# Kernel tuning notes

Hardware: AMD Instinct MI355X
Metric: run time of the kernel (lower is better)

## Reference

```python
"""Two-layer interleaved hybrid streaming-encoder trunk.

Layer i uses token mixer (i mod 2): even layers = forgetting attention (FoX),
odd layers = HGRN2 gated linear recurrence with state expansion. Each mixer
branch is widened Mamba-style: its single combined input projection also
yields a SiLU gate path of the branch width that multiplies the branch output
before the output projection, so each layer is one mixer sub-layer. Sandwich
RMSNorm (pre + post) around each sub-layer; afterwards a per-layer input
embedding p[i] (projected 256 -> D_MODEL) is multiplied by a sigmoid gate of
the residual stream and added.

Inputs:  x (BATCH, SEQ, D_MODEL) float32, p (DEPTH, BATCH, SEQ, 256) float32,
         plus learned parameters.
Output:  (BATCH, SEQ, D_MODEL)
"""
import jax, jax.numpy as jnp
from jax import lax
import numpy as np

D_MODEL = 2048
BATCH = 4
SEQ = 8192
DEPTH = 2

CHUNK = 64
Q_BLOCK = 128
PLE_DIM = 256
HEAD_DIM = 128
N_HEADS_FOX = D_MODEL // HEAD_DIM
EXPAND = 128
N_HEADS_HG = D_MODEL // EXPAND
HG_V_DIM = D_MODEL // N_HEADS_HG
EPS = 1e-6
NEG = -1e30


def rms_norm(x, g):
    xf = x.astype(jnp.float32)
    y = xf * lax.rsqrt(jnp.mean(xf * xf, axis=-1, keepdims=True) + EPS)
    return (y * g.astype(jnp.float32)).astype(x.dtype)


def fox_mixer(xn, w_in, b_f, g_q, g_k, w_out):
    """Forgetting attention, per-frame causal, swept over 128-query blocks."""
    B, S, D = xn.shape
    H, Dh = N_HEADS_FOX, HEAD_DIM
    proj = xn @ w_in
    q, k, v, z, f_logit = jnp.split(proj, [D, 2 * D, 3 * D, 4 * D], axis=-1)
    q = rms_norm(q.reshape(B, S, H, Dh), g_q).transpose(0, 2, 1, 3)
    k = rms_norm(k.reshape(B, S, H, Dh), g_k).transpose(0, 2, 1, 3)
    v = v.reshape(B, S, H, Dh).transpose(0, 2, 1, 3)
    log_f = jax.nn.log_sigmoid((f_logit + b_f).astype(jnp.float32))
    c = jnp.cumsum(log_f, axis=1).transpose(0, 2, 1)
    nb = S // Q_BLOCK
    q_blocks = q.reshape(B, H, nb, Q_BLOCK, Dh).transpose(2, 0, 1, 3, 4)
    c_blocks = c.reshape(B, H, nb, Q_BLOCK).transpose(2, 0, 1, 3)
    kpos = jnp.arange(S)
    scale = 1.0 / np.sqrt(Dh).astype(np.float32)

    def attend(args):
        qb, cqb, bid = args
        qpos = bid * Q_BLOCK + jnp.arange(Q_BLOCK)
        s = jnp.einsum('bhqd,bhkd->bhqk', qb, k).astype(jnp.float32) * scale
        s = s + (cqb[..., :, None] - c[:, :, None, :])
        mask = kpos[None, :] <= qpos[:, None]
        s = jnp.where(mask, s, NEG)
        prob = jax.nn.softmax(s, axis=-1)
        return jnp.einsum('bhqk,bhkd->bhqd', prob.astype(v.dtype), v).astype(v.dtype)

    o = lax.map(attend, (q_blocks, c_blocks, jnp.arange(nb)))
    o = o.transpose(1, 0, 3, 2, 4).reshape(B, S, D)
    return (o * jax.nn.silu(z)) @ w_out


def hgrn2_mixer(xn, w_in, lb, g_o, w_out):
    """HGRN2: S_t = diag(f_t) S_{t-1} + (1-f_t) i_t^T, o_t = S_t^T q_t, chunkwise."""
    B, S, D = xn.shape
    H, dk, dv = N_HEADS_HG, EXPAND, HG_V_DIM
    nc = S // CHUNK
    proj = xn @ w_in
    q, f_logit, i_in, z = jnp.split(proj, 4, axis=-1)
    q = jax.nn.silu(q.astype(jnp.float32))
    forget = lb + (1.0 - lb) * jax.nn.sigmoid(f_logit.astype(jnp.float32))
    k = 1.0 - forget
    g = jnp.log(forget)

    def to_chunks(t, hd):
        return t.reshape(B, nc, CHUNK, H, hd).transpose(1, 0, 3, 2, 4)

    qc, kc, gc = to_chunks(q, dk), to_chunks(k, dk), to_chunks(g, dk)
    vc = to_chunks(i_in.astype(jnp.float32), dv)
    causal = jnp.tril(jnp.ones((CHUNK, CHUNK), dtype=bool))

    def step(state, inp):
        qq, kk, vv, gg = inp
        b = jnp.cumsum(gg, axis=2)
        inter = jnp.einsum('bhtd,bhdv->bhtv', qq * jnp.exp(b), state)
        diff = b[:, :, :, None, :] - b[:, :, None, :, :]
        decay = jnp.exp(jnp.where(causal[:, :, None], diff, -jnp.inf))
        att = jnp.einsum('bhtd,bhsd,bhtsd->bhts', qq, kk, decay)
        intra = jnp.einsum('bhts,bhsv->bhtv', att, vv)
        b_last = b[:, :, -1:, :]
        new_state = jnp.exp(b_last[:, :, 0, :])[..., None] * state + jnp.einsum(
            'bhsd,bhsv->bhdv', kk * jnp.exp(b_last - b), vv)
        return new_state, inter + intra

    s0 = jnp.zeros((B, H, dk, dv), jnp.float32)
    _, o = lax.scan(step, s0, (qc, kc, vc, gc))
    o = o.transpose(1, 0, 3, 2, 4).reshape(B, S, H, dv)
    o = rms_norm(o, g_o).reshape(B, S, D).astype(xn.dtype)
    return (o * jax.nn.silu(z)) @ w_out


def setup_inputs(seed: int = 0) -> dict:
    key = jax.random.key(seed)
    ks = jax.random.split(key, 16)
    D, H = D_MODEL, N_HEADS_FOX
    n_fox = (DEPTH + 1) // 2
    n_hg = DEPTH // 2
    nrm = lambda k, shape, fan: jax.random.normal(k, shape, jnp.float32) * fan ** -0.5
    gain = lambda k, shape: 1.0 + 0.05 * jax.random.normal(k, shape, jnp.float32)
    return {
        "x": jax.random.normal(ks[0], (BATCH, SEQ, D), jnp.float32),
        "p": jax.random.normal(ks[1], (DEPTH, BATCH, SEQ, PLE_DIM), jnp.float32),
        "w_in_fox": nrm(ks[2], (n_fox, D, 4 * D + H), D),
        "b_f_fox": jax.random.uniform(ks[3], (n_fox, H), jnp.float32, 1.0, 4.0),
        "g_q_fox": gain(ks[4], (n_fox, HEAD_DIM)),
        "g_k_fox": gain(ks[5], (n_fox, HEAD_DIM)),
        "w_out_fox": nrm(ks[6], (n_fox, D, D), D),
        "w_in_hg": nrm(ks[7], (n_hg, D, 4 * D), D),
        "lb_logits": 0.1 * jax.random.normal(ks[8], (DEPTH, D), jnp.float32),
        "g_o_hg": gain(ks[9], (n_hg, HG_V_DIM)),
        "w_out_hg": nrm(ks[10], (n_hg, D, D), D),
        "pre_norm": gain(ks[11], (DEPTH, D)),
        "post_norm": gain(ks[12], (DEPTH, D)),
        "w_pe": nrm(ks[13], (DEPTH, PLE_DIM, D), PLE_DIM),
        "w_pg": nrm(ks[14], (DEPTH, D, D), D),
    }


def reference(x, p, w_in_fox, b_f_fox, g_q_fox, g_k_fox, w_out_fox, w_in_hg,
              lb_logits, g_o_hg, w_out_hg, pre_norm, post_norm, w_pe, w_pg):
    gam = jax.nn.softmax(lb_logits.astype(jnp.float32), axis=0)
    lower_bounds = jnp.cumsum(gam, axis=0) - gam[0:1]
    h = x
    for i in range(DEPTH):
        xn = rms_norm(h, pre_norm[i])
        if i % 2 == 0:
            j = i // 2
            y = fox_mixer(xn, w_in_fox[j], b_f_fox[j], g_q_fox[j], g_k_fox[j], w_out_fox[j])
        else:
            j = i // 2
            y = hgrn2_mixer(xn, w_in_hg[j], lower_bounds[i], g_o_hg[j], w_out_hg[j])
        h = h + rms_norm(y, post_norm[i])
        pe = p[i].astype(h.dtype) @ w_pe[i]
        h = h + pe * jax.nn.sigmoid(h @ w_pg[i])
    return h
```

## Files before the change

### kernel.hip

```cpp
#include <hip/hip_runtime.h>
#include <hip/hip_bf16.h>
#include <hip/hip_cooperative_groups.h>
#include <cstdio>
#include <cstdint>
namespace cg = cooperative_groups;

typedef __bf16 bf16x2_t __attribute__((ext_vector_type(2)));
typedef float f32x2_t __attribute__((ext_vector_type(2)));
__device__ __forceinline__ unsigned cvtpk_s(float lo, float hi) { f32x2_t v = {lo, hi}; bf16x2_t b = __builtin_convertvector(v, bf16x2_t); return __builtin_bit_cast(unsigned, b); }
__device__ __forceinline__ float bf_lo(unsigned w) { return __uint_as_float(w << 16); }
__device__ __forceinline__ float bf_hi(unsigned w) { return __uint_as_float(w & 0xffff0000u); }
__device__ __forceinline__ float sigmoidf_(float x) { return __builtin_amdgcn_rcpf(1.0f + __expf(-x)); }
__device__ __forceinline__ float siluf_(float x) { return x * __builtin_amdgcn_rcpf(1.0f + __expf(-x)); }

__device__ __forceinline__ int fresh_tid(int wave_s) { int l; asm volatile("v_mbcnt_lo_u32_b32 %0, -1, 0\n\tv_mbcnt_hi_u32_b32 %0, -1, %0" : "=v"(l)); return wave_s * 64 + l; }

namespace pg8 {
#define PG8_LAS __attribute__((address_space(3)))
typedef unsigned short bf16_t;
typedef short bf16x8 __attribute__((ext_vector_type(8)));
typedef float f32x4 __attribute__((ext_vector_type(4)));
typedef unsigned u32x4 __attribute__((ext_vector_type(4)));
constexpr int BM = 256, BK = 64, HALF = 128, HTB = HALF * BK * 2  , STAGE_BYTES = 8 * HTB, NXCD = 8, WGM = 8;

// ... 100 lines not shown
                    s += (a[0] * a[0] + a[1] * a[1]) + (a[2] * a[2] + a[3] * a[3]) + (b[0] * b[0] + b[1] * b[1]) + (b[2] * b[2] + b[3] * b[3]);
                    *(u32x4*)(Y + (size_t)row * 2048 + col0 + bj * HALF) = pack8bf(a, b); }
                s += __shfl_xor(s, 16); s += __shfl_xor(s, 32);
                if (fq == 0) ss[(size_t)row * 32 + u.pn * 4 + wc] = s; asm volatile("" ::: "memory"); }
    }
};
struct EpiPlain {
    static constexpr bool PERM = true, AFTER_DRAIN = false;
    bf16_t* Y;
    __device__ __forceinline__ void operator()(const f32x4 (&acc)[2][2][4][2], const Unit& u, int wr, int wc, int fr, int fq) const {
        const int row0 = u.pm * BM + wr * 64 + fr, col0 = u.pn * BM + wc * 32 + 8 * fq;
#pragma unroll
        for (int ai = 0; ai < 2; ++ai)
#pragma unroll
            for (int m = 0; m < 4; ++m) { const int row = row0 + ai * HALF + m * 16;
#pragma unroll
                for (int bj = 0; bj < 2; ++bj) *(u32x4*)(Y + (size_t)row * 2048 + col0 + bj * HALF) = pack8bf(acc[ai][bj][m][0], acc[ai][bj][m][1]); }
    }
};
struct EpiPG {
    static constexpr bool PERM = true, AFTER_DRAIN = false;
    const float* R; float* H; const bf16_t* Y; const float* rstdY; const float* gpost; const bf16_t* PE; bf16_t* HB; float* ss;
    __device__ __forceinline__ void operator()(const f32x4 (&acc)[2][2][4][2], const Unit& u, int wr, int wc, int fr, int fq) const {
        const int row0 = u.pm * BM + wr * 64 + fr, col0 = u.pn * BM + wc * 32 + 8 * fq;
        float rs[2][4]; f32x4 g[2][2];
#pragma unroll
        for (int ai = 0; ai < 2; ++ai)
#pragma unroll
            for (int m = 0; m < 4; ++m) rs[ai][m] = rstdY[row0 + ai * HALF + m * 16];
#pragma unroll
        for (int bj = 0; bj < 2; ++bj) { g[bj][0] = *(const f32x4*)(gpost + col0 + bj * HALF); g[bj][1] = *(const f32x4*)(gpost + col0 + bj * HALF + 4); }
#pragma unroll
        for (int ai = 0; ai < 2; ++ai)
#pragma unroll
            for (int m = 0; m < 4; ++m) { const int row = row0 + ai * HALF + m * 16; const float r = rs[ai][m]; float s = 0.f;
#pragma unroll
                for (int bj = 0; bj < 2; ++bj) { const size_t idx = (size_t)row * 2048 + col0 + bj * HALF;
                    const f32x4 r0 = *(const f32x4*)(R + idx), r1 = *(const f32x4*)(R + idx + 4); const u32x4 yv = *(const u32x4*)(Y + idx), pe = *(const u32x4*)(PE + idx);
                    const f32x4 y0 = {bf_lo(yv.x), bf_hi(yv.x), bf_lo(yv.y), bf_hi(yv.y)}, y1 = {bf_lo(yv.z), bf_hi(yv.z), bf_lo(yv.w), bf_hi(yv.w)};
                    const f32x4 h0 = r0 + y0 * r * g[bj][0], h1 = r1 + y1 * r * g[bj][1];
                    const f32x4 a = acc[ai][bj][m][0], b = acc[ai][bj][m][1];
                    f32x4 o0, o1;
                    o0[0] = h0[0] + bf_lo(pe.x) * sigmoidf_(a[0]); o0[1] = h0[1] + bf_hi(pe.x) * sigmoidf_(a[1]); o0[2] = h0[2] + bf_lo(pe.y) * sigmoidf_(a[2]); o0[3] = h0[3] + bf_hi(pe.y) * sigmoidf_(a[3]);
                    o1[0] = h1[0] + bf_lo(pe.z) * sigmoidf_(b[0]); o1[1] = h1[1] + bf_hi(pe.z) * sigmoidf_(b[1]); o1[2] = h1[2] + bf_lo(pe.w) * sigmoidf_(b[2]); o1[3] = h1[3] + bf_hi(pe.w) * sigmoidf_(b[3]);
                    *(f32x4*)(H + idx) = o0; *(f32x4*)(H + idx + 4) = o1;
                    if (HB) { *(u32x4*)(HB + idx) = pack8bf(o0, o1);
                        s += (o0[0] * o0[0] + o0[1] * o0[1]) + (o0[2] * o0[2] + o0[3] * o0[3]) + (o1[0] * o1[0] + o1[1] * o1[1]) + (o1[2] * o1[2] + o1[3] * o1[3]); } }
                if (HB) { s += __shfl_xor(s, 16); s += __shfl_xor(s, 32); if (fq == 0) ss[(size_t)row * 32 + u.pn * 4 + wc] = s; }
                asm volatile("" ::: "memory"); }
    }
};
struct EpiHgIn {
    static constexpr bool PERM = true, AFTER_DRAIN = false;
    bf16_t *SQ; size_t buf_stride; float* G; const float* rstd; const float* lbl;
    __device__ __forceinline__ void operator()(const f32x4 (&acc)[2][2][4][2], const Unit& u, int wr, int wc, int fr, int fq) const {
        const int sec = u.pn >> 3, row0 = u.pm * BM + wr * 64 + fr, col0 = (u.pn & 7) * BM + wc * 32 + 8 * fq;
        float rs[2][4];
#pragma unroll
        for (int ai = 0; ai < 2; ++ai)
#pragma unroll
            for (int m = 0; m < 4; ++m) rs[ai][m] = rstd[row0 + ai * HALF + m * 16];
        if (sec == 1) {
            float lb[2][8];
#pragma unroll
            for (int bj = 0; bj < 2; ++bj)
#pragma unroll
                for (int j = 0; j < 8; ++j) { const int c = col0 + bj * HALF + j; lb[bj][j] = 1.0f / (1.0f + __expf(lbl[c] - lbl[2048 + c])); }
#pragma unroll
            for (int ai = 0; ai < 2; ++ai)
#pragma unroll
                for (int m = 0; m < 4; ++m) { const int row = row0 + ai * HALF + m * 16; const float r = rs[ai][m];
#pragma unroll
                    for (int bj = 0; bj < 2; ++bj) { f32x4 o0, o1;
#pragma unroll
                        for (int j = 0; j < 4; ++j) { o0[j] = lb[bj][j] + (1.f - lb[bj][j]) * sigmoidf_(acc[ai][bj][m][0][j] * r); o1[j] = lb[bj][4 + j] + (1.f - lb[bj][4 + j]) * sigmoidf_(acc[ai][bj][m][1][j] * r); }
                        float* gp = G + (size_t)row * 2048 + col0 + bj * HALF; *(f32x4*)gp = o0; *(f32x4*)(gp + 4) = o1; }
                    asm volatile("" ::: "memory"); }
        } else {
            bf16_t* base = SQ + (size_t)(sec ? sec + 1 : 0) * buf_stride;
#pragma unroll
            for (int ai = 0; ai < 2; ++ai)
#pragma unroll
                for (int m = 0; m < 4; ++m) { const int row = row0 + ai * HALF + m * 16; const float r = rs[ai][m];
#pragma unroll
                    for (int bj = 0; bj < 2; ++bj) { f32x4 a = acc[ai][bj][m][0] * r, b = acc[ai][bj][m][1] * r;
                        if (sec != 2) { a = silu4(a); b = silu4(b); }
                        *(u32x4*)(base + (size_t)row * 2048 + col0 + bj * HALF) = pack8bf(a, b); }
                    asm volatile("" ::: "memory"); }
        }
    }
};

template <class Epi, class Sched, bool ALIGN_EPI = false, bool SP2 = false>
__device__ __forceinline__ void gemm_phase(PG8_LAS unsigned char* lds, const Gemm g, const Sched& S, const Epi& E, int wave_s) {
    const int tid = fresh_tid(wave_s), wid = __builtin_amdgcn_readfirstlane(tid >> 6), lane = tid & 63, wr = wid >> 2, wc = wid & 3, fr = lane & 15, fq = lane >> 4;
    const int K = g.K, nt = K / BK;
    unsigned voffA[2], voffB[2];
#pragma unroll
    for (int i = 0; i < 2; ++i) { int R, C; stage_rc(tid * 16 + i * 8192, R, C); const int Rb = Epi::PERM ? ((R & ~31) + perm32(R & 31)) : R;
        voffA[i] = (unsigned)(R * K + C) * 2u; voffB[i] = (unsigned)(Rb * K + C) * 2u; }
    const size_t kstep = (size_t)(BK * 2);
    const size_t hstep = (size_t)HALF * K * 2;
    const size_t tstep = 2 * hstep;
    const unsigned ldsw = (unsigned)wid * 1024u;
    const int aoff = lds_byte(wr * 64 + fr, fq * 8), boff = lds_byte(wc * 32 + fr, fq * 8);
#define PG8_SA(b, h) (((b) * 2 + (h)) * HTB)
#define PG8_SB(b, h) ((4 + (b) * 2 + (h)) * HTB)
#define PG8_STAGE(bufoff, gbase, voff) do { _Pragma("unroll") for (int _i = 0; _i < 2; ++_i) \
        __builtin_amdgcn_global_load_lds((const unsigned*)((const char*)(gbase) + (voff)[_i]), (PG8_LAS unsigned*)(lds + (bufoff) + ldsw + _i * 8192), 16, 0, 0); } while (0)
#define PG8_LDA(dst, b, h) do { _Pragma("unroll") for (int m = 0; m < 4; ++m) _Pragma("unroll") for (int k = 0; k < 2; ++k) dst[m][k] = *(const PG8_LAS bf16x8*)(lds + PG8_SA(b, h) + aoff + m * 2048 + k * 1024); } while (0)
#define PG8_LDB(dst, b, h) do { _Pragma("unroll") for (int n = 0; n < 2; ++n) _Pragma("unroll") for (int k = 0; k < 2; ++k) dst[n][k] = *(const PG8_LAS bf16x8*)(lds + PG8_SB(b, h) + boff + n * 2048 + k * 1024); } while (0)
#define PG8_MMA(ai, bj, At, Bt) do { __builtin_amdgcn_s_setprio(1); _Pragma("unroll") for (int m = 0; m < 4; ++m) _Pragma("unroll") for (int n = 0; n < 2; ++n) _Pragma("unroll") for (int k = 0; k < 2; ++k) \
        acc[ai][bj][m][n] = __builtin_amdgcn_mfma_f32_16x16x32_bf16(Bt[n][k], At[m][k], acc[ai][bj][m][n], 0, 0, 0); __builtin_amdgcn_s_setprio(0); } while (0)
#define PG8_WAIT_V(n) asm volatile("s_waitcnt vmcnt(" #n ")" ::: "memory")
#define PG8_WAIT_L(n) asm volatile("s_waitcnt lgkmcnt(" #n ")" ::: "memory")
#define PG8_BAR __builtin_amdgcn_s_barrier()
#define PG8_SCHED __builtin_amdgcn_sched_barrier(0)
    Unit cur, nxt; int ui = 0;
    if (!S.next(0, cur)) return;
    f32x4 acc[2][2][4][2];
#pragma unroll
    for (int a = 0; a < 2; ++a)
#pragma unroll
        for (int b = 0; b < 2; ++b)
#pragma unroll
            for (int m = 0; m < 4; ++m)
#pragma unroll
                for (int n = 0; n < 2; ++n) acc[a][b][m][n] = (f32x4){0.f, 0.f, 0.f, 0.f};
    bf16x8 At[4][2], B0[2][2], B1[2][2];
// ... 484 lines not shown
#else
#define PH_BEGIN_1 {
#define PH_END_1 }
#endif
#if (REP >> 2) & 1
#define PH_BEGIN_2 PH_LOOP_
#define PH_END_2 PH_LOOPEND_
#else
#define PH_BEGIN_2 {
#define PH_END_2 }
#endif
#if (REP >> 3) & 1
#define PH_BEGIN_3 PH_LOOP_
#define PH_END_3 PH_LOOPEND_
#else
#define PH_BEGIN_3 {
#define PH_END_3 }
#endif
#if (REP >> 4) & 1
#define PH_BEGIN_4 PH_LOOP_
#define PH_END_4 PH_LOOPEND_
#else
#define PH_BEGIN_4 {
#define PH_END_4 }
#endif
#if (REP >> 5) & 1
#define PH_BEGIN_5 PH_LOOP_
#define PH_END_5 PH_LOOPEND_
#else
#define PH_BEGIN_5 {
#define PH_END_5 }
#endif
#if (REP >> 6) & 1
#define PH_BEGIN_6 PH_LOOP_
#define PH_END_6 PH_LOOPEND_
#else
#define PH_BEGIN_6 {
#define PH_END_6 }
#endif
#if (REP >> 7) & 1
#define PH_BEGIN_7 PH_LOOP_
#define PH_END_7 PH_LOOPEND_
#else
#define PH_BEGIN_7 {
#define PH_END_7 }
#endif
struct Args { const float* in[15]; float* out; unsigned char* ws; };

namespace hg {
constexpr int QS = 272, TS = 144;
constexpr int SET_BYTES = 58368, OFF_Q = 0, OFF_K = 17408, OFF_KT = 34816, OFF_VT = 53248, OFF_DL = 57856;
constexpr int OFF_ST = 2 * SET_BYTES, ST_BYTES = 8704;
#define MFMA16(a, b, c) __builtin_amdgcn_mfma_f32_16x16x32_bf16((a), (b), (c), 0, 0, 0)
__device__ __forceinline__ float mulx(bool fma_form, float a, float b) { return fma_form ? __builtin_fmaf(a, b, 0.f) : a * b; }
__device__ __forceinline__ float omx(bool fma_form, float f) { return fma_form ? __builtin_fmaf(-1.f, f, 1.f) : 1.f - f; }
template <int SET> __device__ __forceinline__ void hgE(LAS unsigned char* lds, const f32x2 (&gv)[16], const unsigned (&qv)[16], int w, int lane) {
    LAS unsigned char* base = lds + SET * SET_BYTES;
    const int cp = lane & 15, rg = lane >> 4;
    float run0 = 1.f, run1 = 1.f;
#pragma unroll
    for (int j = 0; j < 16; ++j) { run0 = mulx(j & 1, run0, gv[j].x); run1 = mulx(!(j & 1), run1, gv[j].y); }
    float i0 = run0, i1 = run1;
    { const float a0 = __shfl_up(i0, 16), a1 = __shfl_up(i1, 16); if (rg >= 1) { i0 = mulx(false, i0, a0); i1 = mulx(true, i1, a1); } }
    { const float a0 = __shfl_up(i0, 32), a1 = __shfl_up(i1, 32); if (rg >= 2) { i0 = mulx(false, i0, a0); i1 = mulx(true, i1, a1); } }
    float pre0 = __shfl_up(i0, 16), pre1 = __shfl_up(i1, 16); if (rg == 0) { pre0 = 1.f; pre1 = 1.f; }
    const float all0 = __shfl(i0, cp + 48), all1 = __shfl(i1, cp + 48);
    unsigned kh0[8], kh1[8]; float kp0 = 0.f, kp1 = 0.f, ea = pre0, eb = pre1;
    LAS unsigned char* qw = base + OFF_Q + (16 * rg) * QS + (32 * w + 2 * cp) * 2;
#pragma unroll
    for (int j = 0; j < 16; ++j) { const bool f0 = (j & 1) != 0, f1 = !f0;
        ea = mulx(f0, ea, gv[j].x); eb = mulx(f1, eb, gv[j].y);
        const float qa = mulx(f0, bf_lo(qv[j]), ea), qb = mulx(f1, bf_hi(qv[j]), eb);
        const float ka = mulx(f0, omx(f0, gv[j].x), __builtin_amdgcn_rcpf(ea)), kb = mulx(f1, omx(f1, gv[j].y), __builtin_amdgcn_rcpf(eb));
        *(LAS unsigned*)(qw + j * QS) = cvtpk_s(qa, qb);
        *(LAS unsigned*)(qw + (OFF_K - OFF_Q) + j * QS) = cvtpk_s(ka, kb);
        const float ha = mulx(f0, ka, all0), hb = mulx(f1, kb, all1);
        if (j & 1) { kh0[j >> 1] = cvtpk_s(kp0, ha); kh1[j >> 1] = cvtpk_s(kp1, hb); } else { kp0 = ha; kp1 = hb; }
    }
    LAS unsigned char* kw = base + OFF_KT + (32 * w + 2 * cp) * TS + rg * 32;
    *(LAS u32x4*)(kw) = (u32x4){kh0[0], kh0[1], kh0[2], kh0[3]}; *(LAS u32x4*)(kw + 16) = (u32x4){kh0[4], kh0[5], kh0[6], kh0[7]};
    *(LAS u32x4*)(kw + TS) = (u32x4){kh1[0], kh1[1], kh1[2], kh1[3]}; *(LAS u32x4*)(kw + TS + 16) = (u32x4){kh1[4], kh1[5], kh1[6], kh1[7]};
    if (rg == 0) *(LAS f32x2*)(base + OFF_DL + (32 * w + 2 * cp) * 4) = (f32x2){all0, all1};
}
__device__ __forceinline__ void hgE4(LAS unsigned char* lds, int set, const f32x4 (&gv)[8], const u32x2 (&qv)[8], int w, int lane) {
    LAS unsigned char* base = lds + set * SET_BYTES;
    const int c4 = lane & 7, rg = lane >> 3;
    float run[4] = {1.f, 1.f, 1.f, 1.f};
#pragma unroll
    for (int j = 0; j < 8; ++j)
#pragma unroll
        for (int k = 0; k < 4; ++k) run[k] = mulx((j + k) & 1, run[k], gv[j][k]);
    float inc[4], pre[4], all[4], e[4];
#pragma unroll
    for (int k = 0; k < 4; ++k) { float v = run[k];
        { const float a = __shfl_up(v, 8); if (rg >= 1) v = mulx(k & 1, v, a); }
        { const float a = __shfl_up(v, 16); if (rg >= 2) v = mulx(!(k & 1), v, a); }
        { const float a = __shfl_up(v, 32); if (rg >= 4) v = mulx(k & 1, v, a); }
        inc[k] = v; }
#pragma unroll
    for (int k = 0; k < 4; ++k) { pre[k] = __shfl_up(inc[k], 8); if (rg == 0) pre[k] = 1.f; all[k] = __shfl(inc[k], c4 + 56); e[k] = pre[k]; }
    float kt[4][8];
    LAS unsigned char* qw = base + OFF_Q + (8 * rg) * QS + (32 * w + 4 * c4) * 2;
#pragma unroll
    for (int j = 0; j < 8; ++j) { float qt[4], kk[4]; const float qf[4] = {bf_lo(qv[j].x), bf_hi(qv[j].x), bf_lo(qv[j].y), bf_hi(qv[j].y)};
#pragma unroll
        for (int k = 0; k < 4; ++k) { const bool f = ((j + k) & 1) != 0;
            e[k] = mulx(f, e[k], gv[j][k]); qt[k] = mulx(f, qf[k], e[k]); kk[k] = mulx(f, omx(f, gv[j][k]), __builtin_amdgcn_rcpf(e[k])); kt[k][j] = mulx(f, kk[k], all[k]); }
        *(LAS u32x2*)(qw + j * QS) = (u32x2){cvtpk_s(qt[0], qt[1]), cvtpk_s(qt[2], qt[3])};
        *(LAS u32x2*)(qw + (OFF_K - OFF_Q) + j * QS) = (u32x2){cvtpk_s(kk[0], kk[1]), cvtpk_s(kk[2], kk[3])};
    }
#pragma unroll
    for (int k = 0; k < 4; ++k)
        *(LAS u32x4*)(base + OFF_KT + (32 * w + 4 * c4 + k) * TS + rg * 16) = (u32x4){cvtpk_s(kt[k][0], kt[k][1]), cvtpk_s(kt[k][2], kt[k][3]), cvtpk_s(kt[k][4], kt[k][5]), cvtpk_s(kt[k][6], kt[k][7])};
    if (rg == 0) *(LAS f32x4*)(base + OFF_DL + (32 * w + 4 * c4) * 4) = (f32x4){all[0], all[1], all[2], all[3]};
}
template <int SET, int VAR = 0> __device__ __forceinline__ void hgM(LAS unsigned char* lds, f32x4 (&st)[2][2], int ti, int lane, char* ob, unsigned ol) {
    const int l16 = lane & 15, kq = lane >> 4;
    const LAS unsigned char* base = lds + SET * SET_BYTES;
    bf16x8 qf[4], kf[4][4], sb[2][4], kt[2][2], vv[2][2]; u32x2 va[2][2], vb2[2][2]; f32x4 dl[2];
    const LAS unsigned char* qrow = base + OFF_Q + (16 * ti + l16) * QS + kq * 16;
    const LAS unsigned char* krow = base + OFF_K + l16 * QS + kq * 16;
    const LAS unsigned char* srow = lds + OFF_ST + SET * ST_BYTES + l16 * QS + kq * 16;
    const LAS unsigned char* vrow = base + OFF_VT + l16 * TS;
#pragma unroll
    for (int kk = 0; kk < 4; ++kk) { qf[kk] = *(const LAS bf16x8*)(qrow + kk * 64); sb[0][kk] = *(const LAS bf16x8*)(srow + kk * 64); sb[1][kk] = *(const LAS bf16x8*)(srow + 16 * QS + kk * 64); }
#pragma unroll
    for (int si = 0; si < 4; ++si)
#pragma unroll
        for (int kk = 0; kk < 4; ++kk) kf[si][kk] = *(const LAS bf16x8*)(krow + si * 16 * QS + kk * 64);
#pragma unroll
    for (int vh = 0; vh < 2; ++vh)
#pragma unroll
        for (int p = 0; p < 2; ++p) { va[vh][p] = *(const LAS u32x2*)(vrow + vh * 16 * TS + kq * 8 + p * 64); vb2[vh][p] = *(const LAS u32x2*)(vrow + vh * 16 * TS + kq * 8 + p * 64 + 32); }
#pragma unroll
    for (int kk = 0; kk < 2; ++kk) { vv[0][kk] = *(const LAS bf16x8*)(vrow + kk * 64 + kq * 16); vv[1][kk] = *(const LAS bf16x8*)(vrow + 16 * TS + kk * 64 + kq * 16);
        kt[0][kk] = *(const LAS bf16x8*)(base + OFF_KT + (32 * ti + l16) * TS + kk * 64 + kq * 16); kt[1][kk] = *(const LAS bf16x8*)(base + OFF_KT + (32 * ti + 16 + l16) * TS + kk * 64 + kq * 16); }
    dl[0] = *(const LAS f32x4*)(base + OFF_DL + (32 * ti + 4 * kq) * 4); dl[1] = *(const LAS f32x4*)(base + OFF_DL + (32 * ti + 16 + 4 * kq) * 4);
    __builtin_amdgcn_sched_barrier(0);
    f32x4 o[2], as[4];
    o[0] = (f32x4){0.f, 0.f, 0.f, 0.f}; o[1] = o[0];
#pragma unroll
    for (int si = 0; si < 4; ++si) as[si] = (f32x4){0.f, 0.f, 0.f, 0.f};
#pragma unroll
    for (int kk = 0; kk < 4; ++kk) { o[0] = MFMA16(qf[kk], sb[0][kk], o[0]); o[1] = MFMA16(qf[kk], sb[1][kk], o[1]);
#pragma unroll
        for (int si = 0; si < 4; ++si) as[si] = MFMA16(kf[si][kk], qf[kk], as[si]); }
#pragma unroll
    for (int ds = 0; ds < 2; ++ds)
#pragma unroll
        for (int vh = 0; vh < 2; ++vh) { st[ds][vh] = st[ds][vh] * dl[ds];
#pragma unroll
            for (int kk = 0; kk < 2; ++kk) st[ds][vh] = MFMA16(kt[ds][kk], vv[vh][kk], st[ds][vh]); }
    const int tq = 16 * ti + l16 - 4 * kq;
#pragma unroll
    for (int si = 0; si < 4; ++si)
#pragma unroll
        for (int j = 0; j < 4; ++j) if (16 * si + j > tq) as[si][j] = 0.f;
#pragma unroll
    for (int p = 0; p < 2; ++p) {
        u32x4 pw; pw.x = cvtpk_s(as[2 * p][0], as[2 * p][1]); pw.y = cvtpk_s(as[2 * p][2], as[2 * p][3]); pw.z = cvtpk_s(as[2 * p + 1][0], as[2 * p + 1][1]); pw.w = cvtpk_s(as[2 * p + 1][2], as[2 * p + 1][3]);
#pragma unroll
        for (int vh = 0; vh < 2; ++vh) { const u32x4 vw = {va[vh][p].x, va[vh][p].y, vb2[vh][p].x, vb2[vh][p].y};
            o[vh] = MFMA16(__builtin_bit_cast(bf16x8, pw), __builtin_bit_cast(bf16x8, vw), o[vh]); }
    }
    if ((VAR & 1) == 0 || o[0][0] == 12345.678f) {
#pragma unroll
    for (int vh = 0; vh < 2; ++vh)
#pragma unroll
        for (int j = 0; j < 4; ++j) *(bf16r*)(ob + (size_t)j * DM * 2 + vh * 32 + ol) = (bf16r)(cvtpk_s(o[vh][j], 0.f) & 0xffffu);
    }
#pragma unroll
    for (int ds = 0; ds < 2; ++ds)
#pragma unroll
        for (int vh = 0; vh < 2; ++vh)
            *(LAS u32x2*)(lds + OFF_ST + (SET ^ 1) * ST_BYTES + (16 * vh + l16) * QS + (32 * ti + 16 * ds + 4 * kq) * 2) = (u32x2){cvtpk_s(st[ds][vh][0], st[ds][vh][1]), cvtpk_s(st[ds][vh][2], st[ds][vh][3])};
}
template <int SET> __device__ __forceinline__ void hgV(LAS unsigned char* lds, const u32x4& v, int mt) {
    LAS bf16r* vt = (LAS bf16r*)(lds + SET * SET_BYTES + OFF_VT + (mt & 3) * 8 * TS + (mt >> 2) * 2);
    vt[0] = (bf16r)(v.x & 0xffffu); vt[TS / 2] = (bf16r)(v.x >> 16); vt[2 * (TS / 2)] = (bf16r)(v.y & 0xffffu); vt[3 * (TS / 2)] = (bf16r)(v.y >> 16);
    vt[4 * (TS / 2)] = (bf16r)(v.z & 0xffffu); vt[5 * (TS / 2)] = (bf16r)(v.z >> 16); vt[6 * (TS / 2)] = (bf16r)(v.w & 0xffffu); vt[7 * (TS / 2)] = (bf16r)(v.w >> 16);
}
template <int VAR = 0> __device__ __forceinline__ void hgrn_item(LAS unsigned char* lds, const bf16r* SQ, const float* G, const bf16r* V, bf16r* O, int item, int tid_in) {
    const int tid = tid_in, lane = tid & 63, w = __builtin_amdgcn_readfirstlane(tid >> 6);
    const int bh = item >> 2, vs = item & 3, b = bh >> 4, h = bh & 15;
    const size_t rowbase = (size_t)b * SEQ;
    constexpr int NC = SEQ / 64;
    if (w < 4) {
        const int c4 = lane & 7, rg = lane >> 3;
        const float* gp = G + (rowbase + 8 * rg) * DM + h * 128 + 32 * w + 4 * c4;
        const bf16r* qp = SQ + (rowbase + 8 * rg) * DM + h * 128 + 32 * w + 4 * c4;
        f32x4 gvA[8], gvB[8], gvC[8]; u32x2 qvA[8], qvB[8], qvC[8];
#define HG_LOADE(GV, QV, c_) do { const int cc_ = (c_) < NC ? (c_) : NC - 1; const size_t adv_ = (size_t)cc_ * 64 * DM; _Pragma("unroll") for (int j = 0; j < 8; ++j) { GV[j] = *(const f32x4*)(gp + adv_ + (size_t)j * DM); QV[j] = *(const u32x2*)(qp + adv_ + (size_t)j * DM); } } while (0)
        HG_LOADE(gvA, qvA, 0); HG_LOADE(gvB, qvB, 1); HG_LOADE(gvC, qvC, 2);
        hgE4(lds, 0, gvA, qvA, w, lane); HG_LOADE(gvA, qvA, 3);
        HBAR();
        for (int c = 0; c < 129; c += 3) {
            hgE4(lds, (c + 1) & 1, gvB, qvB, w, lane); HG_LOADE(gvB, qvB, c + 4); HBAR();
            hgE4(lds, (c + 2) & 1, gvC, qvC, w, lane); HG_LOADE(gvC, qvC, c + 5); HBAR();
            hgE4(lds, (c + 3) & 1, gvA, qvA, w, lane); HG_LOADE(gvA, qvA, c + 6); HBAR();
        }
#undef HG_LOADE
    } else {
        const int ti = w - 4, mt = tid - 256, l16 = lane & 15, kq = lane >> 4;
        const bf16r* vp = V + (rowbase + (mt >> 2)) * DM + h * 128 + vs * 32 + (mt & 3) * 8;
        char* ob = (char*)(O + (rowbase + 16 * ti) * DM + h * 128 + vs * 32);
        const unsigned ol = (4 * kq * DM + l16) * 2;
        for (int i = mt; i < ST_BYTES / 4; i += 256) ((LAS unsigned*)(lds + OFF_ST))[i] = 0u;
        f32x4 st[2][2];
#pragma unroll
        for (int ds = 0; ds < 2; ++ds) { st[ds][0] = (f32x4){0.f, 0.f, 0.f, 0.f}; st[ds][1] = st[ds][0]; }
        u32x4 vA = *(const u32x4*)vp, vB = *(const u32x4*)(vp + (size_t)64 * DM);
        hgV<0>(lds, vA, mt); vA = *(const u32x4*)(vp + (size_t)2 * 64 * DM);
        HBAR();
        for (int c = 0; c < NC; c += 2) {
            if ((VAR & 4) == 0) hgM<0, VAR>(lds, st, ti, lane, ob + (size_t)c * 64 * DM * 2, ol);
            hgV<1>(lds, vB, mt); vB = *(const u32x4*)(vp + (size_t)(c + 3 < NC ? c + 3 : NC - 1) * 64 * DM);
            HBAR();
            if ((VAR & 4) == 0) hgM<1, VAR>(lds, st, ti, lane, ob + (size_t)(c + 1) * 64 * DM * 2, ol);
            hgV<0>(lds, vA, mt); vA = *(const u32x4*)(vp + (size_t)(c + 4 < NC ? c + 4 : NC - 1) * 64 * DM);
            HBAR();
        }
        HBAR();
    }
}
}

__global__ void __launch_bounds__(NTHR, 2) fwd_megakernel(Args args) {
    extern __shared__ __attribute__((aligned(16))) unsigned char lds_raw[];
    cg::grid_group grid = cg::this_grid();
    LAS unsigned char* lds = (LAS unsigned char*)lds_raw;
    const int G = gridDim.x, NGW = G * NWAVES, NGT = G * NTHR;
    const int wave_s = __builtin_amdgcn_readfirstlane((int)threadIdx.x >> 6);
    { const int t0_ = fresh_tid(wave_s); if (t0_ < 2) ((volatile LAS unsigned*)(lds + 147008))[t0_] = 0u; }
    __syncthreads();
    const XcdBarrier xbar = xcd_barrier_post((unsigned*)(args.ws + 4096), (volatile LAS unsigned*)(lds + 147008), wave_s);
#define GRID_BAR() xcd_barrier(xbar)
#define PHASE_IDS() const int tid = fresh_tid(wave_s); const int lane = tid & 63, wave = wave_s; \
    const int gw = blockIdx.x * NWAVES + wave, gt = blockIdx.x * NTHR + tid; (void)lane; (void)gw; (void)gt
    unsigned char* ws = args.ws;
    const float* x = args.in[0]; const float* p = args.in[1]; const float* w_in_fox = args.in[2]; const float* b_f = args.in[3];
    const float* g_q = args.in[4]; const float* g_k = args.in[5]; const float* w_out_fox = args.in[6]; const float* w_in_hg = args.in[7];
    const float* lbl = args.in[8]; const float* g_o = args.in[9]; const float* w_out_hg = args.in[10]; const float* pre_norm = args.in[11];
    const float* post_norm = args.in[12]; const float* w_pe = args.in[13]; const float* w_pg = args.in[14];
    float* out = args.out;
    float* negc = (float*)(ws + WS_NEGC); float* logf = (float*)(ws + WS_LOGF); float* ss = (float*)(ws + WS_SS); float* rstd1 = (float*)(ws + WS_RSTD); float* rstdY = rstd1 + M; float* gbuf = (float*)(ws + WS_GBUF);
    bf16r* WFOX = (bf16r*)(ws + WS_WFOX); bf16r* WOF = (bf16r*)(ws + WS_WOF); bf16r* WHG = (bf16r*)(ws + WS_WHG); bf16r* WOH = (bf16r*)(ws + WS_WOH);
    bf16r* WPE = (bf16r*)(ws + WS_WPE); bf16r* WPG = (bf16r*)(ws + WS_WPG); bf16r* PB = (bf16r*)(ws + WS_PB);
    bf16r* bA = (bf16r*)(ws + WS_A); bf16r* bB = (bf16r*)(ws + WS_B); bf16r* bC = (bf16r*)(ws + WS_C); bf16r* bD = (bf16r*)(ws + WS_D); bf16r* bE = (bf16r*)(ws + WS_E); bf16r* bF = (bf16r*)(ws + WS_F);

#define DEFERRED_CONVERT(gw_, ngw_, gt_, ngt_) do { \
        constexpr int I_SQ = 32 * 64, I_HG = 32 * 256, I_PE = 4 * 64, NITEMS = I_SQ + I_HG + I_SQ + 2 * I_PE + 2 * I_SQ; \
        for (int it = (gw_); it < NITEMS; it += (ngw_)) { int r = it; \
            if (r < I_SQ) { transpose_item(w_out_fox, DM, DM, 64, WOF, nullptr, scr, r, lane); continue; } r -= I_SQ; \
            if (r < I_HG) { transpose_item(w_in_hg, 4 * DM, DM, 256, WHG, pre_norm + DM, scr, r, lane); continue; } r -= I_HG; \
            if (r < I_SQ) { transpose_item(w_out_hg, DM, DM, 64, WOH, nullptr, scr, r, lane); continue; } r -= I_SQ; \
            if (r < I_PE) { transpose_item(w_pe, DM, PLE, 64, WPE, nullptr, scr, r, lane); continue; } r -= I_PE; \
            if (r < I_PE) { transpose_item(w_pe + (size_t)PLE * DM, DM, PLE, 64, WPE + (size_t)DM * PLE, nullptr, scr, r, lane); continue; } r -= I_PE; \
            if (r < I_SQ) { transpose_item(w_pg, DM, DM, 64, WPG, nullptr, scr, r, lane); continue; } r -= I_SQ; \
            transpose_item(w_pg + (size_t)DM * DM, DM, DM, 64, WPG + (size_t)DM * DM, nullptr, scr, r, lane); } \
        for (int i = (gt_); i < 2 * M * PLE / 8; i += (ngt_)) { const f32x4 a = *(const f32x4*)(p + (size_t)i * 8), b2 = *(const f32x4*)(p + (size_t)i * 8 + 4); *(u32x4*)(PB + (size_t)i * 8) = pack8(a, b2); } } while (0)

    PH_BEGIN_0
    {
        PHASE_IDS();
        LAS float* scr = (LAS float*)(lds + wave * 8448);
        for (int it = gw; it < 32 * 256; it += NGW) transpose_item(w_in_fox, NFOX, DM, 256, WFOX, nullptr, scr, it, lane);
        if (G != 256) { DEFERRED_CONVERT(gw, NGW, gt, NGT); }
        for (int i = gt; i < 4096 + 240 * 256; i += NGT) {
            if (i < 4096) { const int n = i & 15, kc = i >> 4; float v[8];
#pragma unroll
                for (int j = 0; j < 8; ++j) v[j] = w_in_fox[(size_t)(kc * 8 + j) * NFOX + 8192 + n];
                u32x4 o; o.x = cvtpk_s(v[0], v[1]); o.y = cvtpk_s(v[2], v[3]); o.z = cvtpk_s(v[4], v[5]); o.w = cvtpk_s(v[6], v[7]);
                *(u32x4*)(WFOX + (size_t)(8192 + n) * DM + kc * 8) = o; }
            else { const int r = i - 4096; *(u32x4*)(WFOX + (size_t)(8208 + (r >> 8)) * DM + (r & 255) * 8) = (u32x4){0u, 0u, 0u, 0u}; } }
        if (blockIdx.x == 0 && tid < 256) gbuf[tid] = tid < 128 ? g_q[tid] : g_k[tid - 128];
// ... 90 lines not shown
                const BR nxt = last ? cur : MKREF(itn, 0);
                causal_swa_block<bf16, bf16>(cur, nxt, SEQ, W, ldsg, S, TH, TH2, wave_s);
                if (last) break;
                cur = nxt; it = itn; L = Ln;
            }
        }
    }
#endif
    GRID_BAR();
    PH_END_2

    PH_BEGIN_3
#if !defined(GMASK) || (GMASK & 2)
    { pg8::Gemm g{bF, WOF, M, DM, DM}; pg8::StaticOrder S; S.init(M, DM, G, (int)blockIdx.x);
      pg8::EpiOutSS E{bB, ss};
      pg8::gemm_phase<pg8::EpiOutSS, pg8::StaticOrder, true, true>(lds, g, S, E, wave_s); }
#endif
    __syncthreads();
#if !defined(GMASK) || (GMASK & 4)
    { int kpe = PLE; asm volatile("" : "+s"(kpe)); pg8::Gemm g{PB, WPE, M, DM, kpe}; pg8::StaticOrder S; S.init(M, DM, G, (int)blockIdx.x);
      pg8::EpiPlain E{bC};
      pg8::gemm_phase<pg8::EpiPlain, pg8::StaticOrder, true, true>(lds, g, S, E, wave_s); }
#endif
    GRID_BAR();
    PH_END_3

    PH_BEGIN_4
    { PHASE_IDS();
    for (int row = gw; row < M; row += NGW) { float s = lane < 32 ? ss[(size_t)row * 32 + lane] : 0.f; const float r = rsqrtf(wave_sum(s) * (1.f / DM) + EPS);
#pragma unroll
        for (int j = 0; j < 8; ++j) { const size_t idx = (size_t)row * DM + j * 256 + lane * 4; const f32x4 xr = *(const f32x4*)(x + idx); const u32x2 yv = *(const u32x2*)(bB + idx);
            const f32x4 g = *(const f32x4*)(post_norm + j * 256 + lane * 4); const f32x4 y = {bf_lo(yv.x), bf_hi(yv.x), bf_lo(yv.y), bf_hi(yv.y)};
            const f32x4 hv = xr + y * r * g; *(u32x2*)(bA + idx) = (u32x2){cvtpk_s(hv[0], hv[1]), cvtpk_s(hv[2], hv[3])}; }
        if (lane == 0) rstdY[row] = r; } }
    GRID_BAR();
    PH_END_4

#if !defined(GMASK) || (GMASK & 8)
    { pg8::Gemm g{bA, WPG, M, DM, DM}; pg8::StaticOrder S; S.init(M, DM, G, (int)blockIdx.x);
      pg8::EpiPG E{x, out, bB, rstdY, post_norm, bC, bF, ss};
      pg8::gemm_phase<pg8::EpiPG, pg8::StaticOrder, true, true>(lds, g, S, E, wave_s); }
#endif
    GRID_BAR();
    { PHASE_IDS();
    for (int row = gt; row < M; row += NGT) { float s = 0.f;
#pragma unroll
        for (int j = 0; j < 8; ++j) { const f32x4 t = *(const f32x4*)(ss + (size_t)row * 32 + 4 * j); s += (t[0] + t[1]) + (t[2] + t[3]); }
        rstd1[row] = rsqrtf(s * (1.f / DM) + EPS); } }
    GRID_BAR();

    PH_BEGIN_5
#if !defined(GMASK) || (GMASK & 16)
    { pg8::Gemm g{bF, WHG, M, 4 * DM, DM}; pg8::StaticOrder S; S.init(M, 4 * DM, G, (int)blockIdx.x);
      pg8::EpiHgIn E{bA, (size_t)(WS_B - WS_A) / 2, (float*)bB, rstd1, lbl};
      pg8::gemm_phase<pg8::EpiHgIn, pg8::StaticOrder, true, true>(lds, g, S, E, wave_s); }
#endif
    GRID_BAR();
    PH_END_5

    PH_BEGIN_6
#ifndef NO_HG
    {
        unsigned* hq = (unsigned*)ws + 512;
        volatile LAS int* hslot = (volatile LAS int*)(lds + 143360);
        for (;;) {
            __syncthreads();
            if (fresh_tid(wave_s) == 0) { int q_ = (int)(xbar.x & 7u), got_ = -1;
                for (int t_ = 0; t_ < 8; ++t_) { const unsigned i_ = atomicAdd(hq + 64 * q_, 1u); if (i_ < 32u) { got_ = q_ * 32 + (int)i_; break; } q_ = (q_ + 1) & 7; }
                hslot[0] = got_; }
            __syncthreads();
            const int item = __builtin_amdgcn_readfirstlane(hslot[0]);
            if (item < 0) break;
            { PHASE_IDS(); hg::hgrn_item<0>(lds, bA, (const float*)bB, bD, bF, item, tid); }
        }
    }
#endif
    GRID_BAR();
    PH_END_6

#ifdef HGPROBE
    { PHASE_IDS();
    for (int i = blockIdx.x; i < BATCH * NH * 4; i += G) {
        const int item = ((G & 31) == 0) ? (((i & 7) * (BATCH * NH / 8) + (i >> 5)) * 4 + ((i >> 3) & 3)) : i;
        hg::hgrn_item<HGPROBE>(lds, bA, (const float*)bB, bD, bF, item, tid); } }
    GRID_BAR();
#endif
    { PHASE_IDS();
    for (int it = gw; it < M * NH / 4; it += NGW) { const size_t off = ((size_t)it * 4 + (lane >> 4)) * 128 + (lane & 15) * 8;
        const u32x4 wv = *(const u32x4*)(bF + off), zv = *(const u32x4*)(bE + off);
        f32x4 a = {bf_lo(wv.x), bf_hi(wv.x), bf_lo(wv.y), bf_hi(wv.y)}, b2 = {bf_lo(wv.z), bf_hi(wv.z), bf_lo(wv.w), bf_hi(wv.w)};
        float s = (a[0] * a[0] + a[1] * a[1]) + (a[2] * a[2] + a[3] * a[3]) + (b2[0] * b2[0] + b2[1] * b2[1]) + (b2[2] * b2[2] + b2[3] * b2[3]);
        s += __shfl_xor(s, 1); s += __shfl_xor(s, 2); s += __shfl_xor(s, 4); s += __shfl_xor(s, 8);
        const float r = rsqrtf(s * (1.f / 128.f) + EPS); const float* gg = g_o + (lane & 15) * 8;
        const f32x4 z0 = {bf_lo(zv.x), bf_hi(zv.x), bf_lo(zv.y), bf_hi(zv.y)}, z1 = {bf_lo(zv.z), bf_hi(zv.z), bf_lo(zv.w), bf_hi(zv.w)};
        a = a * r * *(const f32x4*)gg * z0; b2 = b2 * r * *(const f32x4*)(gg + 4) * z1;
        *(u32x4*)(bF + off) = pack8(a, b2); } }
    GRID_BAR();

    PH_BEGIN_7
#if !defined(GMASK) || (GMASK & 32)
    { pg8::Gemm g{bF, WOH, M, DM, DM}; pg8::StaticOrder S; S.init(M, DM, G, (int)blockIdx.x);
      pg8::EpiOutSS E{bD, ss};
      pg8::gemm_phase<pg8::EpiOutSS, pg8::StaticOrder, true, true>(lds, g, S, E, wave_s); }
#endif
    __syncthreads();
#if !defined(GMASK) || (GMASK & 64)
    { int kpe = PLE; asm volatile("" : "+s"(kpe)); pg8::Gemm g{PB + (size_t)M * PLE, WPE + (size_t)DM * PLE, M, DM, kpe}; pg8::StaticOrder S; S.init(M, DM, G, (int)blockIdx.x);
      pg8::EpiPlain E{bE};
      pg8::gemm_phase<pg8::EpiPlain, pg8::StaticOrder, true, true>(lds, g, S, E, wave_s); }
#endif
    GRID_BAR();
    PH_END_7

    { PHASE_IDS();
    for (int row = gw; row < M; row += NGW) { float s = lane < 32 ? ss[(size_t)row * 32 + lane] : 0.f; const float r = rsqrtf(wave_sum(s) * (1.f / DM) + EPS);
#pragma unroll
        for (int j = 0; j < 8; ++j) { const size_t idx = (size_t)row * DM + j * 256 + lane * 4; const f32x4 xr = *(const f32x4*)(out + idx); const u32x2 yv = *(const u32x2*)(bD + idx);
            const f32x4 g = *(const f32x4*)(post_norm + DM + j * 256 + lane * 4); const f32x4 y = {bf_lo(yv.x), bf_hi(yv.x), bf_lo(yv.y), bf_hi(yv.y)};
            const f32x4 hv = xr + y * r * g; *(u32x2*)(bA + idx) = (u32x2){cvtpk_s(hv[0], hv[1]), cvtpk_s(hv[2], hv[3])}; }
        if (lane == 0) rstdY[row] = r; } }
    GRID_BAR();

#if !defined(GMASK) || (GMASK & 128)
    { pg8::Gemm g{bA, WPG + (size_t)DM * DM, M, DM, DM}; pg8::StaticOrder S; S.init(M, DM, G, (int)blockIdx.x);
      pg8::EpiPG E{out, out, bD, rstdY, post_norm + DM, bE, nullptr, nullptr};
      pg8::gemm_phase<pg8::EpiPG, pg8::StaticOrder, true, true>(lds, g, S, E, wave_s); }
#endif
}

extern "C" void kernel_launch(void* const* d_in, const int* in_sizes, int n_in, void* d_out, int out_size, void* d_ws, size_t ws_size, hipStream_t stream) {
    static int grid = 0;
    if (grid == 0) {
        if (n_in != 15 || out_size != M * DM || ws_size < WS_END) { fprintf(stderr, "kernel_launch: unexpected shapes (n_in %d out %d ws %zu)\n", n_in, out_size, ws_size); grid = -1; return; }
        int dev = 0, cus = 0, per_cu = 0;
        (void)hipGetDevice(&dev); (void)hipDeviceGetAttribute(&cus, hipDeviceAttributeMultiprocessorCount, dev);
        if (hipFuncSetAttribute((const void*)fwd_megakernel, hipFuncAttributeMaxDynamicSharedMemorySize, LDS_BYTES) != hipSuccess) fprintf(stderr, "kernel_launch: hipFuncSetAttribute failed\n");
        if (hipOccupancyMaxActiveBlocksPerMultiprocessor(&per_cu, (const void*)fwd_megakernel, NTHR, LDS_BYTES) != hipSuccess || per_cu < 1) { fprintf(stderr, "kernel_launch: occupancy query says %d\n", per_cu); per_cu = 1; }
// ... 14 lines not shown
```

Baseline: 4.690 ms.

## Store HGRN2 gate as fp16, revert to hgE loader, use static item schedule

Result: no change. 4.640 ms (-1.1%).

```diff
diff --git a/kernel.hip b/kernel.hip
--- a/kernel.hip
+++ b/kernel.hip
@@ -176,7 +176,7 @@
 };
 struct EpiHgIn {
     static constexpr bool PERM = true, AFTER_DRAIN = false;
-    bf16_t *SQ; size_t buf_stride; float* G; const float* rstd; const float* lbl;
+    bf16_t *SQ; size_t buf_stride; bf16_t* G; const float* rstd; const float* lbl;
     __device__ __forceinline__ void operator()(const f32x4 (&acc)[2][2][4][2], const Unit& u, int wr, int wc, int fr, int fq) const {
         const int sec = u.pn >> 3, row0 = u.pm * BM + wr * 64 + fr, col0 = (u.pn & 7) * BM + wc * 32 + 8 * fq;
         float rs[2][4];
@@ -198,7 +198,9 @@
                     for (int bj = 0; bj < 2; ++bj) { f32x4 o0, o1;
 #pragma unroll
                         for (int j = 0; j < 4; ++j) { o0[j] = lb[bj][j] + (1.f - lb[bj][j]) * sigmoidf_(acc[ai][bj][m][0][j] * r); o1[j] = lb[bj][4 + j] + (1.f - lb[bj][4 + j]) * sigmoidf_(acc[ai][bj][m][1][j] * r); }
-                        float* gp = G + (size_t)row * 2048 + col0 + bj * HALF; *(f32x4*)gp = o0; *(f32x4*)(gp + 4) = o1; }
+                        typedef _Float16 f16x8_t __attribute__((ext_vector_type(8)));
+                        const f16x8_t hv = {(_Float16)o0[0], (_Float16)o0[1], (_Float16)o0[2], (_Float16)o0[3], (_Float16)o1[0], (_Float16)o1[1], (_Float16)o1[2], (_Float16)o1[3]};
+                        *(f16x8_t*)(G + (size_t)row * 2048 + col0 + bj * HALF) = hv; }
                     asm volatile("" ::: "memory"); }
         } else {
             bf16_t* base = SQ + (size_t)(sec ? sec + 1 : 0) * buf_stride;
@@ -789,67 +791,37 @@
 constexpr int SET_BYTES = 58368, OFF_Q = 0, OFF_K = 17408, OFF_KT = 34816, OFF_VT = 53248, OFF_DL = 57856;
 constexpr int OFF_ST = 2 * SET_BYTES, ST_BYTES = 8704;
 #define MFMA16(a, b, c) __builtin_amdgcn_mfma_f32_16x16x32_bf16((a), (b), (c), 0, 0, 0)
-__device__ __forceinline__ float mulx(bool fma_form, float a, float b) { return fma_form ? __builtin_fmaf(a, b, 0.f) : a * b; }
-__device__ __forceinline__ float omx(bool fma_form, float f) { return fma_form ? __builtin_fmaf(-1.f, f, 1.f) : 1.f - f; }
-template <int SET> __device__ __forceinline__ void hgE(LAS unsigned char* lds, const f32x2 (&gv)[16], const unsigned (&qv)[16], int w, int lane) {
+template <int SET> __device__ __forceinline__ void hgE(LAS unsigned char* lds, const unsigned (&gh)[16], const unsigned (&qv)[16], int w, int lane) {
     LAS unsigned char* base = lds + SET * SET_BYTES;
+    typedef _Float16 f16x2_t __attribute__((ext_vector_type(2)));
+    f32x2 gv[16];
+#pragma unroll
+    for (int j = 0; j < 16; ++j) { const f16x2_t t = __builtin_bit_cast(f16x2_t, gh[j]); gv[j] = (f32x2){(float)t.x, (float)t.y}; }
     const int cp = lane & 15, rg = lane >> 4;
     float run0 = 1.f, run1 = 1.f;
 #pragma unroll
-    for (int j = 0; j < 16; ++j) { run0 = mulx(j & 1, run0, gv[j].x); run1 = mulx(!(j & 1), run1, gv[j].y); }
+    for (int j = 0; j < 16; ++j) { run0 *= gv[j].x; run1 *= gv[j].y; }
     float i0 = run0, i1 = run1;
-    { const float a0 = __shfl_up(i0, 16), a1 = __shfl_up(i1, 16); if (rg >= 1) { i0 = mulx(false, i0, a0); i1 = mulx(true, i1, a1); } }
-    { const float a0 = __shfl_up(i0, 32), a1 = __shfl_up(i1, 32); if (rg >= 2) { i0 = mulx(false, i0, a0); i1 = mulx(true, i1, a1); } }
+    { const float a0 = __shfl_up(i0, 16), a1 = __shfl_up(i1, 16); if (rg >= 1) { i0 *= a0; i1 *= a1; } }
+    { const float a0 = __shfl_up(i0, 32), a1 = __shfl_up(i1, 32); if (rg >= 2) { i0 *= a0; i1 *= a1; } }
     float pre0 = __shfl_up(i0, 16), pre1 = __shfl_up(i1, 16); if (rg == 0) { pre0 = 1.f; pre1 = 1.f; }
     const float all0 = __shfl(i0, cp + 48), all1 = __shfl(i1, cp + 48);
     unsigned kh0[8], kh1[8]; float kp0 = 0.f, kp1 = 0.f, ea = pre0, eb = pre1;
     LAS unsigned char* qw = base + OFF_Q + (16 * rg) * QS + (32 * w + 2 * cp) * 2;
 #pragma unroll
-    for (int j = 0; j < 16; ++j) { const bool f0 = (j & 1) != 0, f1 = !f0;
-        ea = mulx(f0, ea, gv[j].x); eb = mulx(f1, eb, gv[j].y);
-        const float qa = mulx(f0, bf_lo(qv[j]), ea), qb = mulx(f1, bf_hi(qv[j]), eb);
-        const float ka = mulx(f0, omx(f0, gv[j].x), __builtin_amdgcn_rcpf(ea)), kb = mulx(f1, omx(f1, gv[j].y), __builtin_amdgcn_rcpf(eb));
+    for (int j = 0; j < 16; ++j) {
+        ea *= gv[j].x; eb *= gv[j].y;
+        const float qa = bf_lo(qv[j]) * ea, qb = bf_hi(qv[j]) * eb;
+        const float ka = (1.f - gv[j].x) * __builtin_amdgcn_rcpf(ea), kb = (1.f - gv[j].y) * __builtin_amdgcn_rcpf(eb);
         *(LAS unsigned*)(qw + j * QS) = cvtpk_s(qa, qb);
         *(LAS unsigned*)(qw + (OFF_K - OFF_Q) + j * QS) = cvtpk_s(ka, kb);
-        const float ha = mulx(f0, ka, all0), hb = mulx(f1, kb, all1);
+        const float ha = ka * all0, hb = kb * all1;
         if (j & 1) { kh0[j >> 1] = cvtpk_s(kp0, ha); kh1[j >> 1] = cvtpk_s(kp1, hb); } else { kp0 = ha; kp1 = hb; }
     }
     LAS unsigned char* kw = base + OFF_KT + (32 * w + 2 * cp) * TS + rg * 32;
     *(LAS u32x4*)(kw) = (u32x4){kh0[0], kh0[1], kh0[2], kh0[3]}; *(LAS u32x4*)(kw + 16) = (u32x4){kh0[4], kh0[5], kh0[6], kh0[7]};
     *(LAS u32x4*)(kw + TS) = (u32x4){kh1[0], kh1[1], kh1[2], kh1[3]}; *(LAS u32x4*)(kw + TS + 16) = (u32x4){kh1[4], kh1[5], kh1[6], kh1[7]};
     if (rg == 0) *(LAS f32x2*)(base + OFF_DL + (32 * w + 2 * cp) * 4) = (f32x2){all0, all1};
-}
-__device__ __forceinline__ void hgE4(LAS unsigned char* lds, int set, const f32x4 (&gv)[8], const u32x2 (&qv)[8], int w, int lane) {
-    LAS unsigned char* base = lds + set * SET_BYTES;
-    const int c4 = lane & 7, rg = lane >> 3;
-    float run[4] = {1.f, 1.f, 1.f, 1.f};
-#pragma unroll
-    for (int j = 0; j < 8; ++j)
-#pragma unroll
-        for (int k = 0; k < 4; ++k) run[k] = mulx((j + k) & 1, run[k], gv[j][k]);
-    float inc[4], pre[4], all[4], e[4];
-#pragma unroll
-    for (int k = 0; k < 4; ++k) { float v = run[k];
-        { const float a = __shfl_up(v, 8); if (rg >= 1) v = mulx(k & 1, v, a); }
-        { const float a = __shfl_up(v, 16); if (rg >= 2) v = mulx(!(k & 1), v, a); }
-        { const float a = __shfl_up(v, 32); if (rg >= 4) v = mulx(k & 1, v, a); }
-        inc[k] = v; }
-#pragma unroll
-    for (int k = 0; k < 4; ++k) { pre[k] = __shfl_up(inc[k], 8); if (rg == 0) pre[k] = 1.f; all[k] = __shfl(inc[k], c4 + 56); e[k] = pre[k]; }
-    float kt[4][8];
-    LAS unsigned char* qw = base + OFF_Q + (8 * rg) * QS + (32 * w + 4 * c4) * 2;
-#pragma unroll
-    for (int j = 0; j < 8; ++j) { float qt[4], kk[4]; const float qf[4] = {bf_lo(qv[j].x), bf_hi(qv[j].x), bf_lo(qv[j].y), bf_hi(qv[j].y)};
-#pragma unroll
-        for (int k = 0; k < 4; ++k) { const bool f = ((j + k) & 1) != 0;
-            e[k] = mulx(f, e[k], gv[j][k]); qt[k] = mulx(f, qf[k], e[k]); kk[k] = mulx(f, omx(f, gv[j][k]), __builtin_amdgcn_rcpf(e[k])); kt[k][j] = mulx(f, kk[k], all[k]); }
-        *(LAS u32x2*)(qw + j * QS) = (u32x2){cvtpk_s(qt[0], qt[1]), cvtpk_s(qt[2], qt[3])};
-        *(LAS u32x2*)(qw + (OFF_K - OFF_Q) + j * QS) = (u32x2){cvtpk_s(kk[0], kk[1]), cvtpk_s(kk[2], kk[3])};
-    }
-#pragma unroll
-    for (int k = 0; k < 4; ++k)
-        *(LAS u32x4*)(base + OFF_KT + (32 * w + 4 * c4 + k) * TS + rg * 16) = (u32x4){cvtpk_s(kt[k][0], kt[k][1]), cvtpk_s(kt[k][2], kt[k][3]), cvtpk_s(kt[k][4], kt[k][5]), cvtpk_s(kt[k][6], kt[k][7])};
-    if (rg == 0) *(LAS f32x4*)(base + OFF_DL + (32 * w + 4 * c4) * 4) = (f32x4){all[0], all[1], all[2], all[3]};
 }
 template <int SET, int VAR = 0> __device__ __forceinline__ void hgM(LAS unsigned char* lds, f32x4 (&st)[2][2], int ti, int lane, char* ob, unsigned ol) {
     const int l16 = lane & 15, kq = lane >> 4;
@@ -917,24 +889,25 @@
     vt[0] = (bf16r)(v.x & 0xffffu); vt[TS / 2] = (bf16r)(v.x >> 16); vt[2 * (TS / 2)] = (bf16r)(v.y & 0xffffu); vt[3 * (TS / 2)] = (bf16r)(v.y >> 16);
     vt[4 * (TS / 2)] = (bf16r)(v.z & 0xffffu); vt[5 * (TS / 2)] = (bf16r)(v.z >> 16); vt[6 * (TS / 2)] = (bf16r)(v.w & 0xffffu); vt[7 * (TS / 2)] = (bf16r)(v.w >> 16);
 }
-template <int VAR = 0> __device__ __forceinline__ void hgrn_item(LAS unsigned char* lds, const bf16r* SQ, const float* G, const bf16r* V, bf16r* O, int item, int tid_in) {
+template <int VAR = 0> __device__ __forceinline__ void hgrn_item(LAS unsigned char* lds, const bf16r* SQ, const bf16r* G, const bf16r* V, bf16r* O, int item, int tid_in) {
     const int tid = tid_in, lane = tid & 63, w = __builtin_amdgcn_readfirstlane(tid >> 6);
     const int bh = item >> 2, vs = item & 3, b = bh >> 4, h = bh & 15;
     const size_t rowbase = (size_t)b * SEQ;
     constexpr int NC = SEQ / 64;
     if (w < 4) {
-        const int c4 = lane & 7, rg = lane >> 3;
-        const float* gp = G + (rowbase + 8 * rg) * DM + h * 128 + 32 * w + 4 * c4;
-        const bf16r* qp = SQ + (rowbase + 8 * rg) * DM + h * 128 + 32 * w + 4 * c4;
-        f32x4 gvA[8], gvB[8], gvC[8]; u32x2 qvA[8], qvB[8], qvC[8];
-#define HG_LOADE(GV, QV, c_) do { const int cc_ = (c_) < NC ? (c_) : NC - 1; const size_t adv_ = (size_t)cc_ * 64 * DM; _Pragma("unroll") for (int j = 0; j < 8; ++j) { GV[j] = *(const f32x4*)(gp + adv_ + (size_t)j * DM); QV[j] = *(const u32x2*)(qp + adv_ + (size_t)j * DM); } } while (0)
-        HG_LOADE(gvA, qvA, 0); HG_LOADE(gvB, qvB, 1); HG_LOADE(gvC, qvC, 2);
-        hgE4(lds, 0, gvA, qvA, w, lane); HG_LOADE(gvA, qvA, 3);
+        const int cp = lane & 15, rg = lane >> 4;
+        const bf16r* gp = G + (rowbase + 16 * rg) * DM + h * 128 + 32 * w + 2 * cp;
+        const bf16r* qp = SQ + (rowbase + 16 * rg) * DM + h * 128 + 32 * w + 2 * cp;
+        unsigned gvA[16], gvB[16]; unsigned qvA[16], qvB[16];
+#define HG_LOADE(GV, QV, c_) do { const size_t adv_ = (size_t)(c_) * 64 * DM; _Pragma("unroll") for (int j = 0; j < 16; ++j) { GV[j] = *(const unsigned*)(gp + adv_ + (size_t)j * DM); QV[j] = *(const unsigned*)(qp + adv_ + (size_t)j * DM); } } while (0)
+        HG_LOADE(gvA, qvA, 0); HG_LOADE(gvB, qvB, 1);
+        hgE<0>(lds, gvA, qvA, w, lane); HG_LOADE(gvA, qvA, 2);
         HBAR();
-        for (int c = 0; c < 129; c += 3) {
-            hgE4(lds, (c + 1) & 1, gvB, qvB, w, lane); HG_LOADE(gvB, qvB, c + 4); HBAR();
-            hgE4(lds, (c + 2) & 1, gvC, qvC, w, lane); HG_LOADE(gvC, qvC, c + 5); HBAR();
-            hgE4(lds, (c + 3) & 1, gvA, qvA, w, lane); HG_LOADE(gvA, qvA, c + 6); HBAR();
+        for (int c = 0; c < NC; c += 2) {
+            if ((VAR & 8) == 0) hgE<1>(lds, gvB, qvB, w, lane); if ((VAR & 2) == 0) HG_LOADE(gvB, qvB, (c + 3 < NC ? c + 3 : NC - 1));
+            HBAR();
+            if ((VAR & 8) == 0) hgE<0>(lds, gvA, qvA, w, lane); if ((VAR & 2) == 0) HG_LOADE(gvA, qvA, (c + 4 < NC ? c + 4 : NC - 1));
+            HBAR();
         }
 #undef HG_LOADE
     } else {
@@ -957,7 +930,6 @@
             hgV<0>(lds, vA, mt); vA = *(const u32x4*)(vp + (size_t)(c + 4 < NC ? c + 4 : NC - 1) * 64 * DM);
             HBAR();
         }
-        HBAR();
     }
 }
 }
@@ -1154,7 +1126,7 @@
     PH_BEGIN_5
 #if !defined(GMASK) || (GMASK & 16)
     { pg8::Gemm g{bF, WHG, M, 4 * DM, DM}; pg8::StaticOrder S; S.init(M, 4 * DM, G, (int)blockIdx.x);
-      pg8::EpiHgIn E{bA, (size_t)(WS_B - WS_A) / 2, (float*)bB, rstd1, lbl};
+      pg8::EpiHgIn E{bA, (size_t)(WS_B - WS_A) / 2, bB, rstd1, lbl};
       pg8::gemm_phase<pg8::EpiHgIn, pg8::StaticOrder, true, true>(lds, g, S, E, wave_s); }
 #endif
     GRID_BAR();
@@ -1162,20 +1134,10 @@
 
     PH_BEGIN_6
 #ifndef NO_HG
-    {
-        unsigned* hq = (unsigned*)ws + 512;
-        volatile LAS int* hslot = (volatile LAS int*)(lds + 143360);
-        for (;;) {
-            __syncthreads();
-            if (fresh_tid(wave_s) == 0) { int q_ = (int)(xbar.x & 7u), got_ = -1;
-                for (int t_ = 0; t_ < 8; ++t_) { const unsigned i_ = atomicAdd(hq + 64 * q_, 1u); if (i_ < 32u) { got_ = q_ * 32 + (int)i_; break; } q_ = (q_ + 1) & 7; }
-                hslot[0] = got_; }
-            __syncthreads();
-            const int item = __builtin_amdgcn_readfirstlane(hslot[0]);
-            if (item < 0) break;
-            { PHASE_IDS(); hg::hgrn_item<0>(lds, bA, (const float*)bB, bD, bF, item, tid); }
-        }
-    }
+    { PHASE_IDS();
+    for (int i = blockIdx.x; i < BATCH * NH * 4; i += G) {
+        const int item = ((G & 31) == 0) ? (((i & 7) * (BATCH * NH / 8) + (i >> 5)) * 4 + ((i >> 3) & 3)) : i;
+        hg::hgrn_item<0>(lds, bA, bB, bD, bF, item, tid); } }
 #endif
     GRID_BAR();
     PH_END_6
@@ -1184,7 +1146,7 @@
     { PHASE_IDS();
     for (int i = blockIdx.x; i < BATCH * NH * 4; i += G) {
         const int item = ((G & 31) == 0) ? (((i & 7) * (BATCH * NH / 8) + (i >> 5)) * 4 + ((i >> 3) & 3)) : i;
-        hg::hgrn_item<HGPROBE>(lds, bA, (const float*)bB, bD, bF, item, tid); } }
+        hg::hgrn_item<HGPROBE>(lds, bA, bB, bD, bF, item, tid); } }
     GRID_BAR();
 #endif
     { PHASE_IDS();
```
